# Performance work log

Hardware: AMD Instinct MI355X
Metric: run time of the kernel (lower is better)

## Reference

```python
import jax, jax.numpy as jnp
from jax import lax

D_MODEL = 1024
BATCH = 32
SEQ = 256
DEPTH = 2
DEC_BATCH = 2
DEC_SEQ = 2048
PAST_LEN = 512

GRID_W = 64
HEAD_DIM = 64
NA_HEADS = 8
NA_WIN_R = 8
NA_WIN_C = 16
NA_QC = 16
NA_KC = NA_QC + NA_WIN_C
GQA_HEADS = 8
GQA_KV_HEADS = 2
QKV_WIDTH = 3 * NA_HEADS * HEAD_DIM + (GQA_HEADS + 2 * GQA_KV_HEADS) * HEAD_DIM
ATTN_OUT_WIDTH = (NA_HEADS + GQA_HEADS) * HEAD_DIM
ROPE_BASE = 10000.0
Q_BLOCK = 128
SGU_CHUNK = 128
SGU_GROUPS = 8
SGU_WIDTH = 2 * D_MODEL
FFN_HIDDEN = 2816
N_MOD = 9
N_ATTN_LAYERS = (DEPTH + 1) // 2
N_SGU_LAYERS = DEPTH // 2
EPS = 1e-6
NEG_INF = -1e30


def rms_norm(x, g):
    xf = x.astype(jnp.float32)
    y = xf * lax.rsqrt(jnp.mean(xf * xf, axis=-1, keepdims=True) + EPS)
    return (y * g.astype(jnp.float32)).astype(x.dtype)


def modulation(cond, w, b):
    m = jax.nn.silu(cond) @ w + b
    return m.reshape(cond.shape[0], 1, N_MOD, D_MODEL)


def adaln_input(h, mod, j, g):
    return rms_norm(h, g) * (1 + mod[:, :, 3 * j + 1]) + mod[:, :, 3 * j]


def adaln_gate(mod, j):
    return mod[:, :, 3 * j + 2]


def swiglu(x, w_gu, w_down):
    gate, up = jnp.split(x @ w_gu, 2, axis=-1)
    return (jax.nn.silu(gate) * up) @ w_down


def axial_rope(x):
    T, D = x.shape[1], x.shape[3]
    t = jnp.arange(T)
    half = D // 2
    freqs = ROPE_BASE ** (-jnp.arange(0, half, 2, dtype=jnp.float32) / half)

    def rotate(xa, pos):
        ang = pos.astype(jnp.float32)[:, None] * freqs[None, :]
        cos = jnp.cos(ang)[None, :, None, :]
        sin = jnp.sin(ang)[None, :, None, :]
        x1, x2 = jnp.split(xa.astype(jnp.float32), 2, axis=-1)
        return jnp.concatenate([x1 * cos - x2 * sin, x1 * sin + x2 * cos], axis=-1)

    out = jnp.concatenate([rotate(x[..., :half], t // GRID_W), rotate(x[..., half:], t % GRID_W)], axis=-1)
    return out.astype(x.dtype)


def attn_project(xn, w_in, na_q_g, na_k_g, gqa_q_g, gqa_k_g):
    B, S, _ = xn.shape
    na_w = NA_HEADS * HEAD_DIM
    q_w = GQA_HEADS * HEAD_DIM
    kv_w = GQA_KV_HEADS * HEAD_DIM
    splits = [na_w, 2 * na_w, 3 * na_w, 3 * na_w + q_w, 3 * na_w + q_w + kv_w]
    qa, ka, va, qb, kb, vb = jnp.split(xn @ w_in, splits, axis=-1)
    heads = lambda t: t.reshape(B, S, -1, HEAD_DIM)
    return (rms_norm(heads(qa), na_q_g), rms_norm(heads(ka), na_k_g), heads(va),
            rms_norm(heads(qb), gqa_q_g), rms_norm(heads(kb), gqa_k_g), heads(vb))


def dense_attention(q, k, v):
    B, S, Hq, D = q.shape
    Hk = k.shape[2]
    G = Hq // Hk
    nb = S // Q_BLOCK
    qb = (q * D ** -0.5).reshape(B, nb, Q_BLOCK, Hk, G, D).transpose(1, 0, 2, 3, 4, 5)

    def block(qblk):
        s = jnp.einsum('bqkgd,bskd->bkgqs', qblk, k).astype(jnp.float32)
        p = jax.nn.softmax(s, axis=-1).astype(v.dtype)
        return jnp.einsum('bkgqs,bskd->bqkgd', p, v)

    o = lax.map(block, qb)
    return o.transpose(1, 0, 2, 3, 4, 5).reshape(B, S, Hq, D)


def neighbourhood_attention(q, k, v, ctx_k, ctx_v, rpb):
    B, T, H, D = q.shape
    rows = T // GRID_W
    wr = min(NA_WIN_R, rows)
    ncb = GRID_W // NA_QC
    r = jnp.arange(rows)
    row_idx = jnp.clip(r - wr // 2, 0, rows - wr)[:, None] + jnp.arange(wr)[None, :]
    cb = jnp.arange(ncb)
    col_idx = jnp.clip(cb * NA_QC - NA_WIN_C // 2, 0, GRID_W - NA_KC)[:, None] + jnp.arange(NA_KC)[None, :]
    q_col = cb[:, None] * NA_QC + jnp.arange(NA_QC)[None, :]
    win_start = jnp.clip(q_col - NA_WIN_C // 2, 0, GRID_W - NA_WIN_C)
    kc = col_idx[:, None, :]
    ws = win_start[:, :, None]
    col_ok = (kc >= ws) & (kc < ws + NA_WIN_C)
    dr = row_idx - r[:, None] + NA_WIN_R - 1
    dc = jnp.clip(kc - q_col[:, :, None] + NA_WIN_C - 1, 0, 2 * NA_WIN_C - 2)
    bias = rpb[:, dr[:, None, None, :, None], dc[None, :, :, None, :]]
    bias = jnp.where(col_ok[None, None, :, :, None, :], bias.astype(jnp.float32), NEG_INF)
    n_loc = wr * NA_KC
    bias = bias.reshape(H, rows, ncb, NA_QC, n_loc).transpose(1, 2, 0, 3, 4)

    qg = (q * D ** -0.5).reshape(B, rows, ncb, NA_QC, H, D)
    kg = k.reshape(B, rows, GRID_W, H, D)
    vg = v.reshape(B, rows, GRID_W, H, D)
    ri = row_idx[:, None, :, None]
    ci = col_idx[None, :, None, :]
    kb = kg[:, ri, ci].reshape(B, rows, ncb, n_loc, H, D)
    vb = vg[:, ri, ci].reshape(B, rows, ncb, n_loc, H, D)
    s_loc = jnp.einsum('brnqhd,brnkhd->brnhqk', qg, kb).astype(jnp.float32) + bias[None]
    s_ctx = jnp.einsum('brnqhd,blhd->brnhql', qg, ctx_k).astype(jnp.float32)
    p = jax.nn.softmax(jnp.concatenate([s_loc, s_ctx], axis=-1), axis=-1).astype(v.dtype)
    o = (jnp.einsum('brnhqk,brnkhd->brnqhd', p[..., :n_loc], vb)
         + jnp.einsum('brnhql,blhd->brnqhd', p[..., n_loc:], ctx_v))
    return o.reshape(B, T, H, D)


def merge_heads(oa, ob, w_out):
    B, S = oa.shape[0], oa.shape[1]
    return jnp.concatenate([oa.reshape(B, S, -1), ob.reshape(B, S, -1)], axis=-1) @ w_out


def sgu_mixer(xn, w_in, v_g, w_s, b_s, w_out):
    B, S, _ = xn.shape
    u, v = jnp.split(jax.nn.gelu(xn @ w_in, approximate=False), 2, axis=-1)
    v = rms_norm(v, v_g)
    nc = S // SGU_CHUNK
    gw = SGU_WIDTH // SGU_GROUPS
    vg = v.reshape(B, nc, SGU_CHUNK, SGU_GROUPS, gw)
    sv = jnp.einsum('gts,bcsgd->bctgd', w_s, vg) + b_s.T[None, None, :, :, None]
    gated = u.reshape(B, nc, SGU_CHUNK, SGU_GROUPS, gw) * sv
    return gated.reshape(B, S, SGU_WIDTH) @ w_out


def setup_inputs(seed: int = 0) -> dict:
    key = jax.random.key(seed)
    ks = jax.random.split(key, 27)
    nrm = lambda k, shape, scale: jax.random.normal(k, shape, jnp.float32) * scale
    D = D_MODEL
    return {
        'x_prompt': nrm(ks[0], (BATCH, SEQ, D), 1.0),
        'x_sample': nrm(ks[1], (DEC_BATCH, DEC_SEQ, D), 1.0),
        'cache_na_k': nrm(ks[2], (DEC_BATCH, N_ATTN_LAYERS, PAST_LEN, NA_HEADS, HEAD_DIM), 1.0),
        'cache_na_v': nrm(ks[3], (DEC_BATCH, N_ATTN_LAYERS, PAST_LEN, NA_HEADS, HEAD_DIM), 1.0),
        'cache_gqa_k': nrm(ks[4], (DEC_BATCH, N_ATTN_LAYERS, PAST_LEN, GQA_KV_HEADS, HEAD_DIM), 1.0),
        'cache_gqa_v': nrm(ks[5], (DEC_BATCH, N_ATTN_LAYERS, PAST_LEN, GQA_KV_HEADS, HEAD_DIM), 1.0),
        'c': nrm(ks[6], (DEC_BATCH, D), 1.0),
        'c_ctx': nrm(ks[7], (D,), 1.0),
        'norm_g': 1.0 + nrm(ks[8], (DEPTH, 3, D), 0.1),
        'mod_w': nrm(ks[9], (DEPTH, D, N_MOD * D), 0.5 * D ** -0.5),
        'mod_b': nrm(ks[10], (DEPTH, N_MOD * D), 0.01),
        'ffn1_w_gu': nrm(ks[11], (DEPTH, D, 2 * FFN_HIDDEN), D ** -0.5),
        'ffn1_w_down': nrm(ks[12], (DEPTH, FFN_HIDDEN, D), FFN_HIDDEN ** -0.5),
        'ffn2_w_gu': nrm(ks[13], (DEPTH, D, 2 * FFN_HIDDEN), D ** -0.5),
        'ffn2_w_down': nrm(ks[14], (DEPTH, FFN_HIDDEN, D), FFN_HIDDEN ** -0.5),
        'attn_w_in': nrm(ks[15], (N_ATTN_LAYERS, D, QKV_WIDTH), D ** -0.5),
        'attn_w_out': nrm(ks[16], (N_ATTN_LAYERS, ATTN_OUT_WIDTH, D), ATTN_OUT_WIDTH ** -0.5),
        'na_q_g': 1.0 + nrm(ks[17], (N_ATTN_LAYERS, HEAD_DIM), 0.1),
        'na_k_g': 1.0 + nrm(ks[18], (N_ATTN_LAYERS, HEAD_DIM), 0.1),
        'na_rpb': nrm(ks[19], (N_ATTN_LAYERS, NA_HEADS, 2 * NA_WIN_R - 1, 2 * NA_WIN_C - 1), 0.1),
        'gqa_q_g': 1.0 + nrm(ks[20], (N_ATTN_LAYERS, HEAD_DIM), 0.1),
        'gqa_k_g': 1.0 + nrm(ks[21], (N_ATTN_LAYERS, HEAD_DIM), 0.1),
        'sgu_w_in': nrm(ks[22], (N_SGU_LAYERS, D, 2 * SGU_WIDTH), D ** -0.5),
        'sgu_v_g': 1.0 + nrm(ks[23], (N_SGU_LAYERS, SGU_WIDTH), 0.1),
        'sgu_w_s': nrm(ks[24], (N_SGU_LAYERS, SGU_GROUPS, SGU_CHUNK, SGU_CHUNK), 0.5 * SGU_CHUNK ** -0.5),
        'sgu_b_s': 1.0 + nrm(ks[25], (N_SGU_LAYERS, SGU_GROUPS, SGU_CHUNK), 0.1),
        'sgu_w_out': nrm(ks[26], (N_SGU_LAYERS, SGU_WIDTH, D), SGU_WIDTH ** -0.5),
    }


def reference(x_prompt, x_sample, cache_na_k, cache_na_v, cache_gqa_k, cache_gqa_v, c, c_ctx,
              norm_g, mod_w, mod_b, ffn1_w_gu, ffn1_w_down, ffn2_w_gu, ffn2_w_down,
              attn_w_in, attn_w_out, na_q_g, na_k_g, na_rpb, gqa_q_g, gqa_k_g,
              sgu_w_in, sgu_v_g, sgu_w_s, sgu_b_s, sgu_w_out):
    hp = x_prompt
    hs = x_sample
    na_k_list, na_v_list, gqa_k_list, gqa_v_list = [], [], [], []
    for i in range(DEPTH):
        m_ctx = modulation(c_ctx[None, :], mod_w[i], mod_b[i])
        m_lat = modulation(c, mod_w[i], mod_b[i])

        hp = hp + 0.5 * adaln_gate(m_ctx, 0) * swiglu(adaln_input(hp, m_ctx, 0, norm_g[i, 0]), ffn1_w_gu[i], ffn1_w_down[i])
        hs = hs + 0.5 * adaln_gate(m_lat, 0) * swiglu(adaln_input(hs, m_lat, 0, norm_g[i, 0]), ffn1_w_gu[i], ffn1_w_down[i])

        xp = adaln_input(hp, m_ctx, 1, norm_g[i, 1])
        xs = adaln_input(hs, m_lat, 1, norm_g[i, 1])
        if i % 2 == 0:
            e = i // 2
# ... rest of the reference not shown
```

## Files before the change

### kernel.hip

```cpp
#include <hip/hip_runtime.h>
#include <hip/hip_cooperative_groups.h>
#include <cstdio>
#include <cstdint>
namespace cg = cooperative_groups;

#define LAS __attribute__((address_space(3)))
#define DI __device__ __forceinline__
typedef unsigned short bf16_t;
typedef short bf16x8 __attribute__((ext_vector_type(8)));
typedef float f32x4 __attribute__((ext_vector_type(4)));
typedef float f32x2 __attribute__((ext_vector_type(2)));
typedef float f32x16 __attribute__((ext_vector_type(16)));
typedef unsigned u32x4 __attribute__((ext_vector_type(4)));
typedef unsigned u32x2 __attribute__((ext_vector_type(2)));
typedef __bf16 bf16x2_t __attribute__((ext_vector_type(2)));

constexpr int D = 1024, MTOK = 12288, MP = 8192, FH = 2816, NMOD = 9216;
constexpr float LOG2E = 1.4426950408889634f;
constexpr float EPS = 1e-6f;
constexpr size_t O_NAK = 12582912, O_NAV = 16777216, O_GK = 20971520, O_GV = 22020096;
constexpr size_t MiB = 1u << 20;
constexpr size_t WS_CTL = 0, CTL_BYTES = 704 * 1024;
constexpr size_t WS_RSS = 131072;
constexpr size_t WS_SW = 5 * MiB;
constexpr int SW_QKV = 4 * 3 * 5632, SW_SGU = SW_QKV + 3 * 2560;
constexpr size_t WS_GTAB = 768 * 1024;
constexpr size_t WS_MOD = 448 * 1024;
constexpr size_t WS_KCNA = 2 * MiB, WS_VCNAT = 3 * MiB, WS_KCG = 4 * MiB, WS_VCGT = 4 * MiB + 256 * 1024;
constexpr size_t WS_W = 8 * MiB, FFN_STRIDE = 17301504, FFN_DOWN = 11 * MiB;
constexpr size_t WS_WQK = 74 * MiB, WS_WV = WS_WQK + 3670016, WS_WO = 79 * MiB, WS_WSI = 81 * MiB, WS_WSO = 89 * MiB;
constexpr size_t WS_XN = 96 * MiB;
constexpr size_t WS_R = 120 * MiB;
constexpr size_t R_HID = 0;
constexpr size_t R_QNA = 0, R_KNA = 12 * MiB, R_QG = 24 * MiB, R_KG = 36 * MiB, R_VT = 40 * MiB, R_AO = 58 * MiB;
constexpr size_t R_U = 0, R_VTS = 48 * MiB;
constexpr size_t WS_END = 216 * MiB;
constexpr int LDS_BYTES = 135168;

struct Params { const float* in[27]; float* out; unsigned char* ws; int ph_lo, ph_hi, rep_ph, rep_n; };

DI unsigned pk2(float lo, float hi) { f32x2 v = {lo, hi}; bf16x2_t b = __builtin_convertvector(v, bf16x2_t); return __builtin_bit_cast(unsigned, b); }
DI float bf2f(unsigned short b) { return __builtin_bit_cast(float, (unsigned)b << 16); }
template <int CTRL> DI float dppf(float v) { return __builtin_bit_cast(float, __builtin_amdgcn_update_dpp(0, __builtin_bit_cast(int, v), CTRL, 0xf, 0xf, true)); }
DI float row16_sum(float v) { v += dppf<0xB1>(v); v += dppf<0x4E>(v); v += dppf<0x124>(v); v += dppf<0x128>(v); return v; }
DI float xor16_sum(float v) { const unsigned b = __builtin_bit_cast(unsigned, v); auto r = __builtin_amdgcn_permlane16_swap(b, b, false, false); return __builtin_bit_cast(float, (unsigned)r[0]) + __builtin_bit_cast(float, (unsigned)r[1]); }
DI float xor32_sum(float v) { const unsigned b = __builtin_bit_cast(unsigned, v); auto r = __builtin_amdgcn_permlane32_swap(b, b, false, false); return __builtin_bit_cast(float, (unsigned)r[0]) + __builtin_bit_cast(float, (unsigned)r[1]); }
DI float xor32_max(float v) { const unsigned b = __builtin_bit_cast(unsigned, v); auto r = __builtin_amdgcn_permlane32_swap(b, b, false, false); return fmaxf(__builtin_bit_cast(float, (unsigned)r[0]), __builtin_bit_cast(float, (unsigned)r[1])); }
DI float wave_sum(float v) { return xor32_sum(xor16_sum(row16_sum(v))); }
DI f32x4 quad_transpose(f32x4 v, int q) {
    const bool odd = q & 1, hi2 = q & 2;
    { const float s0 = odd ? v[0] : v[1], s1 = odd ? v[2] : v[3]; const float r0 = dppf<0xB1>(s0), r1 = dppf<0xB1>(s1);
      if (!odd) { v[1] = r0; v[3] = r1; } else { v[0] = r0; v[2] = r1; } }
    { const float s0 = hi2 ? v[0] : v[2], s1 = hi2 ? v[1] : v[3]; const float r0 = dppf<0x4E>(s0), r1 = dppf<0x4E>(s1);
      if (!hi2) { v[2] = r0; v[3] = r1; } else { v[0] = r0; v[1] = r1; } }
    return v;
}
DI float silu_f(float x) { return x * __builtin_amdgcn_rcpf(1.f + __builtin_amdgcn_exp2f(-x * LOG2E)); }
DI f32x2 gelu_pk(f32x2 v) {
    const f32x2 av = __builtin_elementwise_abs(v), d = av * 0.2316418882f + 1.0f;
    f32x2 t; t.x = __builtin_amdgcn_rcpf(d.x); t.y = __builtin_amdgcn_rcpf(d.y);
    f32x2 q = t * 0.5307027145f + (-0.7265760135f); q = q * t + 0.7107068705f; q = q * t + (-0.142248368f); q = q * t + 0.127414796f; q = q * t;
    const f32x2 s = (v * v) * (-0.72134752044f);
    f32x2 e; e.x = __builtin_amdgcn_exp2f(s.x); e.y = __builtin_amdgcn_exp2f(s.y);
    const f32x2 m = v * (q * e), r = v - m;
    f32x2 o; o.x = v.x < 0.f ? m.x : r.x; o.y = v.y < 0.f ? m.y : r.y; return o;
}
DI f32x4 gelu4(f32x4 v) { f32x2 a = gelu_pk((f32x2){v[0], v[1]}), b = gelu_pk((f32x2){v[2], v[3]}); return (f32x4){a.x, a.y, b.x, b.y}; }

namespace pg8 {
constexpr int BM = 256, BK = 64, HALF = 128, HTB = HALF * BK * 2, NXCD = 8, WGM = 8;
DI int lds_byte(int r, int c) { const int st = (r >> 4) * 2 + (c >> 5), rr = r & 15, cc = c & 31, ob = rr * 64 + cc * 2; return st * 1024 + (ob ^ (((ob >> 9) & 1) << 5)); }
DI void stage_rc(int b, int& R, int& C) { const int st = b / 1024, sb = b % 1024, swz = sb ^ (((sb >> 9) & 1) << 5); R = (st >> 1) * 16 + swz / 64; C = (st & 1) * 32 + (swz % 64) / 2; }
DI int perm32(int rho) { const int n = rho >> 4, i = rho & 15; return 8 * (i >> 2) + 4 * n + (i & 3); }

struct Unit { const char* a; const char* b; int pm, pn, kind; };
struct GemmDesc { const char* A; const char* B; int nM, nN, pmoff, pnoff; };
struct Sched2 {
    GemmDesc g0, g1; int nwg0, nwg, G, c; size_t tstep;
    DI void init(const GemmDesc& a, const GemmDesc& b, int K, int G_, int c_) { g0 = a; g1 = b; nwg0 = a.nM * a.nN; nwg = nwg0 + b.nM * b.nN; G = G_; c = c_; tstep = (size_t)BM * K * 2; }
    DI bool next(int i, Unit& u) const {
        const long L = (long)i * G + c; if (L >= nwg) return false;
        int wgid = (int)L;
        if ((G & 7) == 0) { const int q = nwg / NXCD, r = nwg % NXCD, xcd = wgid % NXCD, off = wgid / NXCD; wgid = (xcd < r ? xcd * (q + 1) : r * (q + 1) + (xcd - r) * q) + off; }
        const bool k1 = wgid >= nwg0; if (k1) wgid -= nwg0;
        const int nM = k1 ? g1.nM : g0.nM, nN = k1 ? g1.nN : g0.nN;
        const int nig = WGM * nN, gid = wgid / nig, fm = gid * WGM, gsz = (nM - fm) < WGM ? (nM - fm) : WGM;
        const int lpm = fm + ((wgid % nig) % gsz), lpn = (wgid % nig) / gsz; u.kind = k1 ? 1 : 0;
        u.a = (k1 ? g1.A : g0.A) + (size_t)lpm * tstep; u.b = (k1 ? g1.B : g0.B) + (size_t)lpn * tstep;
        u.pm = lpm + (k1 ? g1.pmoff : g0.pmoff); u.pn = lpn + (k1 ? g1.pnoff : g0.pnoff);
        return true;
    }
};

template <class Epi, class Sched>
DI void gemm_phase(LAS unsigned char* lds, const int tid, const int K, const Sched& S, const Epi& E) {
    const int wid = __builtin_amdgcn_readfirstlane(tid >> 6), lane = tid & 63, wr = wid >> 2, wc = wid & 3, fr = lane & 15, fq = lane >> 4;
    const int nt = K / BK;
    unsigned voffA[2], voffB[2];
#pragma unroll
    for (int i = 0; i < 2; ++i) { int R, C; stage_rc(tid * 16 + i * 8192, R, C); const int Rb = Epi::PERM ? ((R & ~31) + perm32(R & 31)) : R;
        voffA[i] = (unsigned)(R * K + C) * 2u; voffB[i] = (unsigned)(Rb * K + C) * 2u; }
    const size_t kstep = (size_t)(BK * 2);
    const size_t hstep = (size_t)HALF * K * 2;
    const unsigned ldsw = (unsigned)wid * 1024u;
    const int aoff = lds_byte(wr * 64 + fr, fq * 8), boff = lds_byte(wc * 32 + fr, fq * 8);
#define PG8_SA(b, h) (((b) * 2 + (h)) * HTB)
#define PG8_SB(b, h) ((4 + (b) * 2 + (h)) * HTB)
#define PG8_STAGE(bufoff, gbase, voff) do { _Pragma("unroll") for (int _i = 0; _i < 2; ++_i) \
        __builtin_amdgcn_global_load_lds((const unsigned*)((const char*)(gbase) + (voff)[_i]), (LAS unsigned*)(lds + (bufoff) + ldsw + _i * 8192), 16, 0, 0); } while (0)
#define PG8_LDA(dst, b, h) do { _Pragma("unroll") for (int m = 0; m < 4; ++m) _Pragma("unroll") for (int k = 0; k < 2; ++k) dst[m][k] = *(const LAS bf16x8*)(lds + PG8_SA(b, h) + aoff + m * 2048 + k * 1024); } while (0)
#define PG8_LDB(dst, b, h) do { _Pragma("unroll") for (int n = 0; n < 2; ++n) _Pragma("unroll") for (int k = 0; k < 2; ++k) dst[n][k] = *(const LAS bf16x8*)(lds + PG8_SB(b, h) + boff + n * 2048 + k * 1024); } while (0)
#define PG8_MMA(ai, bj, At, Bt) do { __builtin_amdgcn_s_setprio(1); _Pragma("unroll") for (int m = 0; m < 4; ++m) _Pragma("unroll") for (int n = 0; n < 2; ++n) _Pragma("unroll") for (int k = 0; k < 2; ++k) \
        acc[ai][bj][m][n] = __builtin_amdgcn_mfma_f32_16x16x32_bf16(Bt[n][k], At[m][k], acc[ai][bj][m][n], 0, 0, 0); __builtin_amdgcn_s_setprio(0); } while (0)
#define PG8_WAIT_V(n) asm volatile("s_waitcnt vmcnt(" #n ")" ::: "memory")
#define PG8_WAIT_L(n) asm volatile("s_waitcnt lgkmcnt(" #n ")" ::: "memory")
#define PG8_BAR __builtin_amdgcn_s_barrier()
#define PG8_SCHED __builtin_amdgcn_sched_barrier(0)
    Unit cur, nxt; int ui = 0;
    if (!S.next(0, cur)) return;
    f32x4 acc[2][2][4][2];
#pragma unroll
    for (int a = 0; a < 2; ++a)
#pragma unroll
        for (int b = 0; b < 2; ++b)
#pragma unroll
            for (int m = 0; m < 4; ++m)
#pragma unroll
                for (int n = 0; n < 2; ++n) acc[a][b][m][n] = (f32x4){0.f, 0.f, 0.f, 0.f};
    bf16x8 At[4][2], B0[2][2], B1[2][2];
    const char* cA = cur.a; const char* cB = cur.b;
    PG8_STAGE(PG8_SB(0, 0), cB, voffB); PG8_STAGE(PG8_SB(0, 1), cB + hstep, voffB); PG8_STAGE(PG8_SA(0, 0), cA, voffA); PG8_STAGE(PG8_SA(0, 1), cA + hstep, voffA);
    if (wr == 1) PG8_BAR;
    PG8_WAIT_V(2); PG8_BAR;
    PG8_STAGE(PG8_SB(1, 0), cB + kstep, voffB); PG8_STAGE(PG8_SA(1, 0), cA + kstep, voffA); PG8_STAGE(PG8_SB(1, 1), cB + hstep + kstep, voffB);
    PG8_WAIT_V(6); PG8_BAR;
    for (;;) {
        const bool has_next = S.next(ui + 1, nxt);
        const char* nA = has_next ? nxt.a : cA; const char* nB = has_next ? nxt.b : cB;
        for (int t = 0; t < nt; t += 2) {
// ... 144 lines not shown
            const int cond = u.pm < 32 ? 0 : 1 + ((u.pm - 32) >> 3);
            f32x4 sv[2][2];
#pragma unroll
            for (int bj = 0; bj < 2; ++bj)
#pragma unroll
                for (int n = 0; n < 2; ++n) sv[bj][n] = *(const f32x4*)(sw + cond * 2560 + u.pn * 256 + bj * 128 + wc * 32 + 16 * n + 4 * fq);
            float rs8[8];
#pragma unroll
            for (int it = 0; it < 8; ++it) rs8[it] = rss[u.pm * 256 + (it >> 2) * 128 + wr * 64 + (it & 3) * 16 + fr];
            float freq[4];
#pragma unroll
            for (int i = 0; i < 4; ++i) freq[i] = __builtin_amdgcn_exp2f(-(float)(4 * fq + i) * (0.0625f * 13.287712379549449f));
#pragma unroll
            for (int ai = 0; ai < 2; ++ai)
#pragma unroll
                for (int m = 0; m < 4; ++m) {
                    const int row = u.pm * 256 + ai * 128 + wr * 64 + m * 16 + fr;
                    f32x4 y[2][2]; float ss = 0.f; const float rin = rsqrtf(rs8[ai * 4 + m] * (1.f / D) + EPS);
#pragma unroll
                    for (int bj = 0; bj < 2; ++bj)
#pragma unroll
                        for (int n = 0; n < 2; ++n) { y[bj][n] = acc[ai][bj][m][n] * rin + sv[bj][n]; const f32x4 x = y[bj][n]; ss += (x[0] * x[0] + x[1] * x[1]) + (x[2] * x[2] + x[3] * x[3]); }
                    ss = xor32_sum(xor16_sum(ss));
                    const float rstd = rsqrtf(ss * (1.f / 64.f) + EPS);
#pragma unroll
                    for (int bj = 0; bj < 2; ++bj)
#pragma unroll
                        for (int n = 0; n < 2; ++n) y[bj][n] = y[bj][n] * rstd * gv[bj][n];
                    if (rope) {
                        const int t = (row - MP) & 2047;
#pragma unroll
                        for (int bj = 0; bj < 2; ++bj) {
                            const float pos = (float)(bj == 0 ? (t >> 6) : (t & 63));
#pragma unroll
                            for (int i = 0; i < 4; ++i) {
                                const float ang = pos * freq[i]; const float sn = __sinf(ang), cs = __cosf(ang);
                                const float x1 = y[bj][0][i], x2 = y[bj][1][i];
                                y[bj][0][i] = x1 * cs - x2 * sn; y[bj][1][i] = x1 * sn + x2 * cs;
                            }
                        }
                    }
                    if (u.pm < 32 && (type == 1 || type == 3)) {
                        const size_t oo = (type == 1 ? O_NAK + (size_t)row * 512 : O_GK + (size_t)row * 128) + h * 64;
                        float* o = out + oo;
#pragma unroll
                        for (int bj = 0; bj < 2; ++bj)
#pragma unroll
                            for (int n = 0; n < 2; ++n) *(f32x4*)(o + 32 * bj + 16 * n + 4 * fq) = y[bj][n];
                    }
                    bf16_t* dp = dst + (size_t)row * 64 + 4 * fq;
#pragma unroll
                    for (int bj = 0; bj < 2; ++bj)
#pragma unroll
                        for (int n = 0; n < 2; ++n) { const f32x4 v = y[bj][n] * qs; u32x2 w; w.x = pk2(v[0], v[1]); w.y = pk2(v[2], v[3]); *(u32x2*)(dp + 32 * bj + 16 * n) = w; }
                    __builtin_amdgcn_sched_barrier(0);
                }
        } else {
            const int condt = u.pn < 32 ? 0 : 1 + ((u.pn - 32) >> 3);
            f32x4 rt[2][2]; float sw8[8];
#pragma unroll
            for (int bj = 0; bj < 2; ++bj)
#pragma unroll
                for (int n = 0; n < 2; ++n) { const f32x4 q4 = *(const f32x4*)(rss + u.pn * 256 + bj * 128 + wc * 32 + 16 * n + 4 * fq);
#pragma unroll
                    for (int i = 0; i < 4; ++i) rt[bj][n][i] = rsqrtf(q4[i] * (1.f / D) + EPS); }
#pragma unroll
            for (int it = 0; it < 8; ++it) { const int dv = u.pm * 256 + (it >> 2) * 128 + wr * 64 + (it & 3) * 16 + fr; sw8[it] = sw[condt * 2560 + 1792 + (dv < 768 ? dv : 0)]; }
#pragma unroll
            for (int ai = 0; ai < 2; ++ai)
#pragma unroll
                for (int m = 0; m < 4; ++m) {
                    const int dv = u.pm * 256 + ai * 128 + wr * 64 + m * 16 + fr;
                    if (dv < 640) {
                        const float swv = sw8[ai * 4 + m];
#pragma unroll
                        for (int bj = 0; bj < 2; ++bj)
#pragma unroll
                            for (int n = 0; n < 2; ++n) {
                                const int tok0 = u.pn * 256 + bj * 128 + wc * 32 + 16 * n + 4 * fq;
                                const f32x4 v = acc[ai][bj][m][n] * rt[bj][n] + swv;
                                u32x2 w; w.x = pk2(v[0], v[1]); w.y = pk2(v[2], v[3]);
                                *(u32x2*)(vt + (size_t)dv * MTOK + tok0) = w;
                                if (u.pn < 32) {
                                    const int q = fr & 3; const f32x4 w4 = quad_transpose(v, q); const int dvb = dv - q;
                                    if (dv < 512) *(f32x4*)(out + O_NAV + (size_t)(tok0 + q) * 512 + dvb) = w4;
                                    else *(f32x4*)(out + O_GV + (size_t)(tok0 + q) * 128 + (dvb - 512)) = w4;
                                }
                            }
                    }
                    __builtin_amdgcn_sched_barrier(0);
                }
        }
    }
};
struct EpiSGU {
    static constexpr bool PERM = true, KWAIT = false; bf16_t* U; bf16_t* VTS; float* rowss; const float* rss; const float* sw;
    DI void operator()(const f32x4 (&acc)[2][2][4][2], const pg8::Unit& u, int wr, int wc, int fr, int fq) const {
        asm volatile("" : "+v"(fr), "+v"(fq));
        const int r0 = u.pm * 256 + wr * 64 + fr, c0 = u.pn * 256 + wc * 32 + 8 * fq;
        bf16_t* base = u.kind ? VTS : U; const size_t ld = u.kind ? (size_t)MTOK : (size_t)2048;
        const int condc = u.kind ? (u.pn < 32 ? 0 : 1 + ((u.pn - 32) >> 3)) : (u.pm < 32 ? 0 : 1 + ((u.pm - 32) >> 3));
        f32x4 cs[2][2];
#pragma unroll
        for (int bj = 0; bj < 2; ++bj)
#pragma unroll
            for (int n = 0; n < 2; ++n) {
                if (u.kind == 0) cs[bj][n] = *(const f32x4*)(sw + condc * 4096 + c0 + bj * 128 + 4 * n);
                else { const f32x4 q4 = *(const f32x4*)(rss + c0 + bj * 128 + 4 * n);
#pragma unroll
                    for (int i = 0; i < 4; ++i) cs[bj][n][i] = rsqrtf(q4[i] * (1.f / D) + EPS); }
            }
        f32x4 sq[2][2];
#pragma unroll
        for (int bj = 0; bj < 2; ++bj)
#pragma unroll
            for (int n = 0; n < 2; ++n) sq[bj][n] = (f32x4){0.f, 0.f, 0.f, 0.f};
        float rs8[8];
#pragma unroll
        for (int it = 0; it < 8; ++it) { const int row = r0 + (it >> 2) * 128 + (it & 3) * 16; rs8[it] = u.kind ? sw[condc * 4096 + 2048 + row] : rss[row]; }
#pragma unroll
        for (int ai = 0; ai < 2; ++ai)
#pragma unroll
            for (int m = 0; m < 4; ++m) {
                const int row = r0 + ai * 128 + m * 16;
                const float rsc = u.kind ? rs8[ai * 4 + m] : rsqrtf(rs8[ai * 4 + m] * (1.f / D) + EPS);
                bf16_t* rowp = base + (size_t)row * ld + c0;
#pragma unroll
                for (int bj = 0; bj < 2; ++bj) {
                    const f32x4 x0 = u.kind ? acc[ai][bj][m][0] * cs[bj][0] + rsc : acc[ai][bj][m][0] * rsc + cs[bj][0];
                    const f32x4 x1 = u.kind ? acc[ai][bj][m][1] * cs[bj][1] + rsc : acc[ai][bj][m][1] * rsc + cs[bj][1];
                    const f32x4 a = gelu4(x0), b = gelu4(x1);
                    sq[bj][0] += a * a; sq[bj][1] += b * b;
                    u32x4 w; w.x = pk2(a[0], a[1]); w.y = pk2(a[2], a[3]); w.z = pk2(b[0], b[1]); w.w = pk2(b[2], b[3]); *(u32x4*)(rowp + bj * 128) = w; }
                __builtin_amdgcn_sched_barrier(0);
            }
        if (u.kind) {
#pragma unroll
            for (int bj = 0; bj < 2; ++bj)
#pragma unroll
                for (int n = 0; n < 2; ++n)
#pragma unroll
                    for (int i = 0; i < 4; ++i) {
                        float s = sq[bj][n][i];
                        s = row16_sum(s);
                        if (fr == 0) atomicAdd(rowss + c0 + bj * 128 + 4 * n + i, s);
                    }
        }
    }
};

struct TItem { const float* src; bf16_t* dst0; bf16_t* dst1; int ldw, Kd; };
DI void titem_load(const TItem& t, int lane, float (&v)[64]) {
#pragma unroll
    for (int i = 0; i < 64; ++i) v[i] = t.src[(size_t)i * t.ldw + lane];
}
DI void titem_finish(const TItem& t, LAS float* scr, int lane, const float (&v)[64]) {
#pragma unroll
    for (int i = 0; i < 64; ++i) scr[i * 65 + lane] = v[i];
    asm volatile("s_waitcnt lgkmcnt(0)" ::: "memory");
    const int c = lane & 7;
#pragma unroll
    for (int j = 0; j < 8; ++j) { const int n = (lane >> 3) + 8 * j; const LAS float* s = scr + (8 * c) * 65 + n;
        u32x4 o; o.x = pk2(s[0 * 65], s[1 * 65]); o.y = pk2(s[2 * 65], s[3 * 65]); o.z = pk2(s[4 * 65], s[5 * 65]); o.w = pk2(s[6 * 65], s[7 * 65]);
        bf16_t* d = (j < 4 ? t.dst0 + (size_t)n * t.Kd : t.dst1 + (size_t)(n - 32) * t.Kd) + 8 * c;
        *(u32x4*)d = o; }
    asm volatile("s_waitcnt lgkmcnt(0)" ::: "memory");
}
DI void convert_list(const Params& p, unsigned char* ws, LAS unsigned char* lds, int mask, int gw, int ngw, int wid, int lane) {
    LAS float* scr = (LAS float*)(lds + wid * 16640);
// ... 180 lines not shown
        const int ns = T.nsteps;
        u32x4 pa, pb, pc, pd; at_gload(T, 0, tid, pc, pd); at_gload(T, 1, tid, pa, pb);
        bf16x8 qf[4];
#pragma unroll
        for (int ks = 0; ks < 4; ++ks) qf[ks] = *(const bf16x8*)(q + r32 * 64 + ks * 16 + hi * 8);
        at_lstore(lds, 0, tid, pc, pd);
        float mrun = -1e30f, lrun = 0.f; f32x16 o0, o1;
#pragma unroll
        for (int i = 0; i < 16; ++i) { o0[i] = 0.f; o1[i] = 0.f; }
        __syncthreads();
        for (int u = 0; u < ns; ++u) {
            if (u + 1 < ns) at_lstore(lds, (u + 1) & 1, tid, pa, pb);
            if (u + 2 < ns) at_gload(T, u + 2, tid, pa, pb);
            bool active = true; const bool local = (T.type == 2 && u >= 8); int kr = 0;
            if (local) { kr = T.urow0 + (u - 8); active = (kr >= row0) && (kr < row0 + 8); }
            if (active) {
                const LAS unsigned char* kb = lds + AT_KBUF + (u & 1) * 64 * AT_ROW + r32 * AT_ROW + hi * 16;
                const LAS unsigned char* vb = lds + AT_VBUF + (u & 1) * 64 * AT_ROW + r32 * AT_ROW + hi * 16;
                f32x16 st[2];
#pragma unroll
                for (int h2 = 0; h2 < 2; ++h2) {
                    bf16x8 kf[4];
#pragma unroll
                    for (int ks = 0; ks < 4; ++ks) kf[ks] = *(const LAS bf16x8*)(kb + h2 * 32 * AT_ROW + ks * 32);
#pragma unroll
                    for (int i = 0; i < 16; ++i) st[h2][i] = 0.f;
#pragma unroll
                    for (int ks = 0; ks < 4; ++ks) st[h2] = MFMA32(kf[ks], qf[ks], st[h2]);
                }
                if (local) {
                    const int dr = kr - r + 7; const int qc = 32 * cblk + r32; const int wsq = min(max(qc - 8, 0), 48);
#pragma unroll
                    for (int h2 = 0; h2 < 2; ++h2) {
                        const int base = dr * 31 + 15 - qc + 32 * h2 + 4 * hi;
#pragma unroll
                        for (int i = 0; i < 16; ++i) { const int ko = (i & 3) + 8 * (i >> 2); const int kc = 32 * h2 + 4 * hi + ko; const bool ok = (kc >= wsq) && (kc < wsq + 16);
                            const float bias = rpb_l[ok ? base + ko : 0]; st[h2][i] = ok ? st[h2][i] + bias : -1e30f; }
                    }
                }
                float mx = fmaxf(fmaxf(st[0][0], st[0][1]), fmaxf(st[1][0], st[1][1]));
#pragma unroll
                for (int i = 2; i < 16; i += 2) mx = fmaxf(mx, fmaxf(fmaxf(st[0][i], st[0][i + 1]), fmaxf(st[1][i], st[1][i + 1])));
                mx = xor32_max(mx);
                if (__any(mx > mrun)) {
                    const float mnew = fmaxf(mrun, mx), alpha = __builtin_amdgcn_exp2f(mrun - mnew); mrun = mnew;
                    lrun *= alpha;
#pragma unroll
                    for (int i = 0; i < 16; ++i) { o0[i] *= alpha; o1[i] *= alpha; }
                }
                float ps0 = 0.f, ps1 = 0.f;
#pragma unroll
                for (int i = 0; i < 16; ++i) { st[0][i] = __builtin_amdgcn_exp2f(st[0][i] - mrun); ps0 += st[0][i]; st[1][i] = __builtin_amdgcn_exp2f(st[1][i] - mrun); ps1 += st[1][i]; }
                lrun += ps0 + ps1;
#pragma unroll
                for (int h2 = 0; h2 < 2; ++h2) {
                    u32x4 p0, p1;
                    p0.x = pk2(st[h2][0], st[h2][1]); p0.y = pk2(st[h2][2], st[h2][3]); p0.z = pk2(st[h2][4], st[h2][5]); p0.w = pk2(st[h2][6], st[h2][7]);
                    p1.x = pk2(st[h2][8], st[h2][9]); p1.y = pk2(st[h2][10], st[h2][11]); p1.z = pk2(st[h2][12], st[h2][13]); p1.w = pk2(st[h2][14], st[h2][15]);
                    const bf16x8 pf0 = __builtin_bit_cast(bf16x8, p0), pf1 = __builtin_bit_cast(bf16x8, p1);
                    bf16x8 vf[4];
#pragma unroll
                    for (int db = 0; db < 2; ++db)
#pragma unroll
                        for (int s = 0; s < 2; ++s) vf[db * 2 + s] = *(const LAS bf16x8*)(vb + db * 32 * AT_ROW + h2 * 64 + s * 32);
                    o0 = MFMA32(vf[0], pf0, o0); o0 = MFMA32(vf[1], pf1, o0);
                    o1 = MFMA32(vf[2], pf0, o1); o1 = MFMA32(vf[3], pf1, o1);
                }
            }
            __syncthreads();
        }
        lrun = xor32_sum(lrun);
        const float inv = 1.f / lrun;
        bf16_t* op = o + (size_t)r32 * D + 4 * hi;
#pragma unroll
        for (int gq = 0; gq < 4; ++gq) {
            u32x2 w0, w1;
            w0.x = pk2(o0[4 * gq] * inv, o0[4 * gq + 1] * inv); w0.y = pk2(o0[4 * gq + 2] * inv, o0[4 * gq + 3] * inv);
            w1.x = pk2(o1[4 * gq] * inv, o1[4 * gq + 1] * inv); w1.y = pk2(o1[4 * gq + 2] * inv, o1[4 * gq + 3] * inv);
            *(u32x2*)(op + 8 * gq) = w0; *(u32x2*)(op + 32 + 8 * gq) = w1;
        }
    }
}

DI void spatial_phase(const Params& p, unsigned char* ws, int wid, int lane, int cb, int G) {
    unsigned char* R = ws + WS_R;
    bf16_t* U = (bf16_t*)(R + R_U); const bf16_t* VTS = (const bf16_t*)(R + R_VTS);
    const float* rowss = (const float*)(ws + WS_CTL + 4096);
    const float* Ws = p.in[24]; const float* bs = p.in[25]; const float* vg = p.in[23];
    const int r32 = lane & 31, hi = lane >> 5, tb = wid & 3, dh = wid >> 2;
    for (int unit = cb; unit < 768; unit += G) {
        const int c = unit >> 3, g = unit & 7;
        bf16x8 bfr[8];
        const float* wsr = Ws + ((size_t)g * 128 + 32 * tb + r32) * 128;
#pragma unroll
        for (int ks = 0; ks < 8; ++ks) { const int s0 = 16 * ks + 8 * hi;
            const f32x4 w0 = *(const f32x4*)(wsr + s0), w1 = *(const f32x4*)(wsr + s0 + 4);
            const f32x4 q0 = *(const f32x4*)(rowss + 128 * c + s0), q1 = *(const f32x4*)(rowss + 128 * c + s0 + 4);
            f32x4 r0, r1;
#pragma unroll
            for (int i = 0; i < 4; ++i) { r0[i] = rsqrtf(q0[i] * (1.f / 2048.f) + EPS); r1[i] = rsqrtf(q1[i] * (1.f / 2048.f) + EPS); }
            u32x4 w; w.x = pk2(w0[0] * r0[0], w0[1] * r0[1]); w.y = pk2(w0[2] * r0[2], w0[3] * r0[3]); w.z = pk2(w1[0] * r1[0], w1[1] * r1[1]); w.w = pk2(w1[2] * r1[2], w1[3] * r1[3]);
            bfr[ks] = __builtin_bit_cast(bf16x8, w); }
        const int t = 128 * c + 32 * tb + r32; const float bias = bs[g * 128 + 32 * tb + r32];
#pragma unroll 1
        for (int db = 0; db < 4; ++db) {
            f32x16 acc;
#pragma unroll
            for (int i = 0; i < 16; ++i) acc[i] = 0.f;
            const bf16_t* vrow = VTS + (size_t)(256 * g + 128 * dh + 32 * db + r32) * MTOK + 128 * c + 8 * hi;
#pragma unroll
            for (int ks = 0; ks < 8; ++ks) { const bf16x8 a = *(const bf16x8*)(vrow + 16 * ks); acc = MFMA32(a, bfr[ks], acc); }
#pragma unroll
            for (int gq = 0; gq < 4; ++gq) { const int d = 256 * g + 128 * dh + 32 * db + 8 * gq + 4 * hi;
                const f32x4 vg4 = *(const f32x4*)(vg + d); bf16_t* up = U + (size_t)t * 2048 + d; const u32x2 uu = *(const u32x2*)up;
                const float u0 = bf2f((unsigned short)(uu.x & 0xffffu)), u1 = bf2f((unsigned short)(uu.x >> 16)), u2 = bf2f((unsigned short)(uu.y & 0xffffu)), u3 = bf2f((unsigned short)(uu.y >> 16));
                u32x2 w; w.x = pk2(u0 * (acc[4 * gq] * vg4[0] + bias), u1 * (acc[4 * gq + 1] * vg4[1] + bias)); w.y = pk2(u2 * (acc[4 * gq + 2] * vg4[2] + bias), u3 * (acc[4 * gq + 3] * vg4[3] + bias));
                *(u32x2*)up = w; }
        }
    }
}

#define XB_TMO      128
#define XB_XCNT(j)  (256  + 64 * (j))
#define XB_XSUB(j)  (1280 + 64 * (j))
#define XB_XGEN(j)  (2304 + 64 * (j))
#define XB_TOP      3328
#define XB_TOPGEN   3392
#define XCD_BAR_WORDS 3456
#define XB_SPIN_CAP (1u << 18)
DI unsigned xb_ld(unsigned* p)              { return __hip_atomic_load(p, __ATOMIC_RELAXED, __HIP_MEMORY_SCOPE_AGENT); }
DI unsigned xb_add(unsigned* p, unsigned v) { return __hip_atomic_fetch_add(p, v, __ATOMIC_RELAXED, __HIP_MEMORY_SCOPE_AGENT); }
DI unsigned xb_xcc_id() { return (unsigned)__builtin_amdgcn_s_getreg((3 << 11) | 20) & 0xFu; }
#define XB_SPIN(cond, bar) do { unsigned _sp = 0; while (cond) { __builtin_amdgcn_s_sleep(1); \
    if ((++_sp & 255u) == 0u) { if (xb_ld(&(bar)[XB_TMO])) break; if (_sp > XB_SPIN_CAP) { atomicAdd(&(bar)[XB_TMO], 1u); break; } } } } while (0)
struct XcdBarrier { unsigned* bar; unsigned x; volatile LAS unsigned* st; };
DI XcdBarrier xcd_barrier_post(unsigned* bar, volatile LAS unsigned* st, int tid) {
    XcdBarrier b; b.bar = bar; b.x = xb_xcc_id(); b.st = st;
    if (tid == 0) (void)xb_add(&bar[XB_XCNT(b.x)], 1u);
    return b;
}
DI void xcd_barrier_complete(unsigned* bar, unsigned x, unsigned& nloc, unsigned& nx) {
    const unsigned G = gridDim.x * gridDim.y * gridDim.z;
    unsigned sum, cnt, mine, sp = 0u;
    for (;;) {
        sum = 0u; cnt = 0u; mine = 0u;
#pragma unroll
        for (unsigned j = 0; j < 16; ++j) { const unsigned c = xb_ld(&bar[XB_XCNT(j)]); sum += c; cnt += (c > 0u) ? 1u : 0u; mine = (j == x) ? c : mine; }
        if (sum == G) break;
        __builtin_amdgcn_s_sleep(1);
        if ((++sp & 255u) == 0u) { if (xb_ld(&bar[XB_TMO])) break; if (sp > XB_SPIN_CAP) { atomicAdd(&bar[XB_TMO], 1u); break; } }
    }
    nloc = mine > 0u ? mine : 1u; nx = cnt > 0u ? cnt : 1u;
}
DI void xcd_barrier(const XcdBarrier& b, int tid) {
    asm volatile("s_waitcnt vmcnt(0)" ::: "memory");
    __syncthreads();
    if (tid == 0) {
        unsigned* bar = b.bar;
        __builtin_amdgcn_s_waitcnt(0);
        unsigned nloc = b.st[0], nx = b.st[1];
        if (nloc == 0u) { xcd_barrier_complete(bar, b.x, nloc, nx); b.st[0] = nloc; b.st[1] = nx; }
        const unsigned old = xb_add(&bar[XB_XSUB(b.x)], 1u);
        const unsigned gen = old / nloc;
        if (old + 1u == (gen + 1u) * nloc) {
            __builtin_amdgcn_fence(__ATOMIC_RELEASE, "agent");
            asm volatile("s_waitcnt vmcnt(0)" ::: "memory");
            const unsigned og = xb_add(&bar[XB_TOP], 1u);
            const unsigned tg = og / nx;
            if (og + 1u == (tg + 1u) * nx) xb_add(&bar[XB_TOPGEN], 1u);
            else XB_SPIN(xb_ld(&bar[XB_TOPGEN]) == tg, bar);
            __builtin_amdgcn_fence(__ATOMIC_ACQUIRE, "agent");
            xb_add(&bar[XB_XGEN(b.x)], 1u);
            asm volatile("s_waitcnt vmcnt(0)" ::: "memory");
        } else {
            XB_SPIN(xb_ld(&bar[XB_XGEN(b.x)]) == gen, bar);
            __builtin_amdgcn_fence(__ATOMIC_ACQUIRE, "agent");
            asm volatile("s_waitcnt vmcnt(0)" ::: "memory");
        }
    }
    __syncthreads();
}

__global__ void __launch_bounds__(512, 2) mega_fwd(Params p) {
    extern __shared__ __attribute__((aligned(16))) unsigned char lds_raw[];
    LAS unsigned char* lds = (LAS unsigned char*)lds_raw;
    volatile LAS unsigned* misc = (volatile LAS unsigned*)(lds + LDS_BYTES - 64);
    const int wave_s = __builtin_amdgcn_readfirstlane((int)threadIdx.x >> 6);
    { const int t0 = wave_s * 64 + (int)__lane_id(); if (t0 < 4) misc[t0] = 0u; }
    __syncthreads();
    XcdBarrier bar = xcd_barrier_post((unsigned*)(p.ws + WS_CTL + 65536), misc, wave_s * 64 + (int)__lane_id());
    for (int ph = p.ph_lo; ph < p.ph_hi; ++ph) {
      const int nrep = (ph == p.rep_ph) ? p.rep_n : 1;
      for (int rep = 0; rep < nrep; ++rep) {
        int wv_ = wave_s; asm volatile("" : "+s"(wv_)); int lid_; asm volatile("v_mbcnt_lo_u32_b32 %0, -1, 0\n\tv_mbcnt_hi_u32_b32 %0, -1, %0" : "=&v"(lid_)); int tid = wv_ * 64 + lid_;
        int cb = blockIdx.x; asm volatile("" : "+s"(cb));
        int G = gridDim.x; asm volatile("" : "+s"(G));
        size_t wz = 0; asm volatile("" : "+s"(wz)); unsigned char* ws = p.ws + wz;
        const int lane = tid & 63, wid = __builtin_amdgcn_readfirstlane(tid >> 6);
        const int gw = cb * 8 + wid, ngw = G * 8;
        const bf16_t* XN = (const bf16_t*)(ws + WS_XN);
        const float* mod = (const float*)(ws + WS_MOD);
        float* rssb = (float*)(ws + WS_CTL + WS_RSS); const float* swb = (const float*)(ws + WS_SW);
        const bool tailmode = G >= 224;
        unsigned* tailcnt = (unsigned*)(ws + WS_CTL + 57344);
        if (ph == 0) prep_phase(p, ws, lds, tid, wid, lane, cb, G);
        else if (ph == 1) phase1(p, ws, gw, ngw, lane);
        else {
            const int l = (ph - 2) / 7, r = (ph - 2) % 7;
            if (r == 0 || r == 5) {
                const int f = (r == 5) ? 1 : 0, mi = l * 2 + f, ni = l * 3 + (f ? 2 : 0);
                const char* Wg = (const char*)(ws + WS_W + (size_t)mi * FFN_STRIDE);
                pg8::GemmDesc g0{(const char*)XN, Wg, tailmode ? 32 : 48, 22, 0, 0}, g1{(const char*)XN + (size_t)32 * 256 * D * 2, Wg, tailmode ? 16 : 0, tailmode ? 20 : 0, 32, 0};
                pg8::Sched2 S; S.init(g0, g1, D, G, cb);
                EpiGU E{(bf16_t*)(ws + WS_R + R_HID), rssb + ni * MTOK, swb + mi * 3 * 5632};
                pg8::gemm_phase<EpiGU, pg8::Sched2>(lds, tid, D, S, E);
            } else if (r == 1 || r == 6 || r == 4) {
                const char* A; const char* B; int K, jdx, nl, nj; float w;
                if (r == 4) { jdx = 1; w = 1.f; nl = l; nj = 2; if (l == 0) { A = (const char*)(ws + WS_R + R_AO); B = (const char*)(ws + WS_WO); K = 1024; } else { A = (const char*)(ws + WS_R + R_U); B = (const char*)(ws + WS_WSO); K = 2048; } }
                else { const int f = (r == 6) ? 1 : 0, mi = l * 2 + f; jdx = f ? 2 : 0; w = 0.5f; A = (const char*)(ws + WS_R + R_HID); B = (const char*)(ws + WS_W + (size_t)mi * FFN_STRIDE + FFN_DOWN); K = FH;
                       if (f == 0) { nl = l; nj = 1; } else { nl = l + 1; nj = 0; } }
                pg8::GemmDesc g0{A, B, 48, 4, 0, 0}, g1{nullptr, nullptr, 0, 0, 0, 0};
                pg8::Sched2 S; S.init(g0, g1, K, G, cb);
                const int ffn = (r == 4) ? -1 : l * 2 + ((r == 6) ? 1 : 0);
                EpiRes E{p.out, mod, p.in[8], ws, p.in[0], p.in[1], l, 3 * jdx + 2, nl < 2 ? nl * 3 + nj : -1, (tailmode && ffn >= 0) ? tailcnt + ffn * 256 : nullptr};
                pg8::gemm_phase<EpiRes, pg8::Sched2>(lds, tid, K, S, E);
                if (cb >= 192 && G > 192) {
                    int lid2; asm volatile("v_mbcnt_lo_u32_b32 %0, -1, 0\n\tv_mbcnt_hi_u32_b32 %0, -1, %0" : "=&v"(lid2)); int tid2 = wv_ * 64 + lid2;
                    if (tailmode && ffn >= 0 && cb < 224) {
                        const char* Wg = (const char*)(ws + WS_W + (size_t)ffn * FFN_STRIDE);
                        pg8::GemmDesc t0{(const char*)XN + (size_t)32 * 256 * D * 2, Wg + (size_t)20 * 256 * D * 2, 16, 2, 32, 20}, t1{nullptr, nullptr, 0, 0, 0, 0};
                        pg8::Sched2 ST; ST.init(t0, t1, D, 32, cb - 192);
                        EpiGU EG{(bf16_t*)(ws + WS_R + R_HID), rssb + (l * 3 + ((r == 6) ? 2 : 0)) * MTOK, swb + ffn * 3 * 5632};
                        pg8::gemm_phase<EpiGU, pg8::Sched2>(lds, tid2, D, ST, EG);
                        pg8::Unit tu; ST.next(0, tu);
                        asm volatile("s_waitcnt vmcnt(0)" ::: "memory"); __syncthreads();
                        asm volatile("v_mbcnt_lo_u32_b32 %0, -1, 0\n\tv_mbcnt_hi_u32_b32 %0, -1, %0" : "=&v"(lid2)); tid2 = wv_ * 64 + lid2;
                        if (tid2 == 0) { __builtin_amdgcn_fence(__ATOMIC_RELEASE, "agent"); asm volatile("s_waitcnt vmcnt(0)" ::: "memory");
                                        __hip_atomic_fetch_add(tailcnt + ffn * 256 + (tu.pm - 32) * 16, 1u, __ATOMIC_RELAXED, __HIP_MEMORY_SCOPE_AGENT); }
                        __syncthreads();
                    }
                    const int igw = (cb - 192) * 8 + wid, ingw = (G - 192) * 8;
                    if (ph == 3) { conv_caches(p, ws, (cb - 192) * 512 + tid2, (G - 192) * 512); convert_list(p, ws, lds, (1 << 1) | (1 << 5) | (1 << 9), igw, ingw, wid, lid2); }
                    else if (ph == 6) { mod_gemv(p, ws, lds, 1, 2, igw, ingw, tid2, lid2); convert_list(p, ws, lds, (1 << 2), igw, ingw, wid, lid2); sw_rows(p, ws, (1 << 1), igw, ingw, lid2); }
                    else if (ph == 8) { convert_list(p, ws, lds, (1 << 6) | (1 << 10), igw, ingw, wid, lid2); sw_rows(p, ws, (1 << 2), igw, ingw, lid2); }
                    else if (ph == 10) { convert_list(p, ws, lds, (1 << 3) | (1 << 7) | (1 << 11), igw, ingw, wid, lid2); sw_rows(p, ws, (1 << 6), igw, ingw, lid2); }
                    else if (ph == 13) sw_rows(p, ws, (1 << 3), igw, ingw, lid2);
                }
            } else if (r == 2) {
                if (l == 0) {
                    pg8::GemmDesc g0{(const char*)XN, (const char*)(ws + WS_WQK), 48, 7, 0, 0}, g1{(const char*)(ws + WS_WV), (const char*)XN, 3, 48, 0, 0};
                    pg8::Sched2 S; S.init(g0, g1, D, G, cb);
                    unsigned char* R = ws + WS_R;
                    EpiQKV E{(bf16_t*)(R + R_QNA), (bf16_t*)(R + R_VT), p.out, (const float*)(ws + WS_GTAB), rssb + 1 * MTOK, swb + SW_QKV};
                    pg8::gemm_phase<EpiQKV, pg8::Sched2>(lds, tid, D, S, E);
                } else {
                    pg8::GemmDesc g0{(const char*)XN, (const char*)(ws + WS_WSI), 48, 8, 0, 0}, g1{(const char*)(ws + WS_WSI + (size_t)2048 * D * 2), (const char*)XN, 8, 48, 0, 0};
                    pg8::Sched2 S; S.init(g0, g1, D, G, cb);
                    EpiSGU E{(bf16_t*)(ws + WS_R + R_U), (bf16_t*)(ws + WS_R + R_VTS), (float*)(ws + WS_CTL + 4096), rssb + 4 * MTOK, swb + SW_SGU};
                    pg8::gemm_phase<EpiSGU, pg8::Sched2>(lds, tid, D, S, E);
                }
            } else {
                if (l == 0) attn_phase(p, ws, lds, tid, wid, lane, rep); else spatial_phase(p, ws, wid, lane, cb, G);
            }
        }
        if (ph + 1 < p.ph_hi || rep + 1 < nrep) {
            { XcdBarrier b2 = bar; size_t bz = 0; asm volatile("" : "+s"(bz)); b2.bar = bar.bar + bz; xcd_barrier(b2, tid); }
        }
      }
    }
}

extern "C" void kernel_launch(void* const* d_in, const int* in_sizes, int n_in, void* d_out, int out_size, void* d_ws, size_t ws_size, hipStream_t stream) {
    static int grid = 0;
    if (grid == 0) {
        if (n_in != 27 || ws_size < WS_END) { fprintf(stderr, "kernel_launch: unexpected n_in %d / ws_size %zu\n", n_in, ws_size); grid = -1; return; }
        int dev = 0, cus = 0, per_cu = 0;
        (void)hipGetDevice(&dev);
        (void)hipDeviceGetAttribute(&cus, hipDeviceAttributeMultiprocessorCount, dev);
        if (hipFuncSetAttribute((const void*)mega_fwd, hipFuncAttributeMaxDynamicSharedMemorySize, LDS_BYTES) != hipSuccess) { fprintf(stderr, "kernel_launch: hipFuncSetAttribute failed\n"); grid = -1; return; }
        if (hipOccupancyMaxActiveBlocksPerMultiprocessor(&per_cu, (const void*)mega_fwd, 512, LDS_BYTES) != hipSuccess || per_cu < 1) { fprintf(stderr, "kernel_launch: occupancy query says %d\n", per_cu); grid = -1; (void)hipGetLastError(); return; }
        grid = cus;
    }
    if (grid < 0) return;
    (void)hipMemsetAsync((char*)d_ws + WS_CTL, 0, CTL_BYTES, stream);
    Params p{};
    for (int i = 0; i < 27; ++i) p.in[i] = (const float*)d_in[i];
    p.out = (float*)d_out; p.ws = (unsigned char*)d_ws; p.ph_lo = 0; p.ph_hi = 16; p.rep_ph = -1; p.rep_n = 1;
    void* args[] = {&p};
    hipError_t e = hipLaunchCooperativeKernel((const void*)mega_fwd, dim3(grid), dim3(512), args, LDS_BYTES, stream);
    if (e != hipSuccess) fprintf(stderr, "cooperative launch failed: %s (grid %d)\n", hipGetErrorString(e), grid);
}
```

Before: 1.383 ms.

## Stage SGU spatial V tile through LDS and prefetch U, simplify V cache stores

The spatial gating phase now loads each unit's 256x128 VTS tile with coalesced 16-byte global loads, stages it in padded LDS, and feeds the MFMAs from LDS instead of strided per-lane global reads. It also prefetches all U values and gate vectors up front and fully unrolls the db loop, which raises register pressure. Separately, the QKV epilogue drops the DPP quad transpose and writes the V cache outputs with scalar strided stores, trading shuffle work for less coalesced global writes.

Measured after the change: 1.357 ms. No clear change (-1.9%).

```diff
diff --git a/kernel.hip b/kernel.hip
--- a/kernel.hip
+++ b/kernel.hip
@@ -47,14 +47,6 @@
 DI float xor32_sum(float v) { const unsigned b = __builtin_bit_cast(unsigned, v); auto r = __builtin_amdgcn_permlane32_swap(b, b, false, false); return __builtin_bit_cast(float, (unsigned)r[0]) + __builtin_bit_cast(float, (unsigned)r[1]); }
 DI float xor32_max(float v) { const unsigned b = __builtin_bit_cast(unsigned, v); auto r = __builtin_amdgcn_permlane32_swap(b, b, false, false); return fmaxf(__builtin_bit_cast(float, (unsigned)r[0]), __builtin_bit_cast(float, (unsigned)r[1])); }
 DI float wave_sum(float v) { return xor32_sum(xor16_sum(row16_sum(v))); }
-DI f32x4 quad_transpose(f32x4 v, int q) {
-    const bool odd = q & 1, hi2 = q & 2;
-    { const float s0 = odd ? v[0] : v[1], s1 = odd ? v[2] : v[3]; const float r0 = dppf<0xB1>(s0), r1 = dppf<0xB1>(s1);
-      if (!odd) { v[1] = r0; v[3] = r1; } else { v[0] = r0; v[2] = r1; } }
-    { const float s0 = hi2 ? v[0] : v[2], s1 = hi2 ? v[1] : v[3]; const float r0 = dppf<0x4E>(s0), r1 = dppf<0x4E>(s1);
-      if (!hi2) { v[2] = r0; v[3] = r1; } else { v[0] = r0; v[1] = r1; } }
-    return v;
-}
 DI float silu_f(float x) { return x * __builtin_amdgcn_rcpf(1.f + __builtin_amdgcn_exp2f(-x * LOG2E)); }
 DI f32x2 gelu_pk(f32x2 v) {
     const f32x2 av = __builtin_elementwise_abs(v), d = av * 0.2316418882f + 1.0f;
@@ -365,9 +357,8 @@
                                 u32x2 w; w.x = pk2(v[0], v[1]); w.y = pk2(v[2], v[3]);
                                 *(u32x2*)(vt + (size_t)dv * MTOK + tok0) = w;
                                 if (u.pn < 32) {
-                                    const int q = fr & 3; const f32x4 w4 = quad_transpose(v, q); const int dvb = dv - q;
-                                    if (dv < 512) *(f32x4*)(out + O_NAV + (size_t)(tok0 + q) * 512 + dvb) = w4;
-                                    else *(f32x4*)(out + O_GV + (size_t)(tok0 + q) * 128 + (dvb - 512)) = w4;
+                                    if (dv < 512) { float* o = out + O_NAV + (size_t)tok0 * 512 + dv; o[0] = v[0]; o[512] = v[1]; o[1024] = v[2]; o[1536] = v[3]; }
+                                    else { float* o = out + O_GV + (size_t)tok0 * 128 + (dv - 512); o[0] = v[0]; o[128] = v[1]; o[256] = v[2]; o[384] = v[3]; }
                                 }
                             }
                     }
@@ -714,7 +705,7 @@
     }
 }
 
-DI void spatial_phase(const Params& p, unsigned char* ws, int wid, int lane, int cb, int G) {
+DI void spatial_phase(const Params& p, unsigned char* ws, LAS unsigned char* lds, int tid, int wid, int lane, int cb, int G) {
     unsigned char* R = ws + WS_R;
     bf16_t* U = (bf16_t*)(R + R_U); const bf16_t* VTS = (const bf16_t*)(R + R_VTS);
     const float* rowss = (const float*)(ws + WS_CTL + 4096);
@@ -722,6 +713,19 @@
     const int r32 = lane & 31, hi = lane >> 5, tb = wid & 3, dh = wid >> 2;
     for (int unit = cb; unit < 768; unit += G) {
         const int c = unit >> 3, g = unit & 7;
+        const int t = 128 * c + 32 * tb + r32;
+        u32x4 stg[8];
+#pragma unroll
+        for (int j = 0; j < 8; ++j) stg[j] = *(const u32x4*)(VTS + (size_t)(256 * g + (tid >> 4) + 32 * j) * MTOK + 128 * c + (tid & 15) * 8);
+        u32x2 uu[4][4];
+#pragma unroll
+        for (int db = 0; db < 4; ++db)
+#pragma unroll
+            for (int gq = 0; gq < 4; ++gq) uu[db][gq] = *(const u32x2*)(U + (size_t)t * 2048 + 256 * g + 128 * dh + 32 * db + 8 * gq + 4 * hi);
+        __syncthreads();
+#pragma unroll
+        for (int j = 0; j < 8; ++j) *(LAS u32x4*)(lds + ((tid >> 4) + 32 * j) * 272 + (tid & 15) * 16) = stg[j];
+        __syncthreads();
         bf16x8 bfr[8];
         const float* wsr = Ws + ((size_t)g * 128 + 32 * tb + r32) * 128;
 #pragma unroll
@@ -733,20 +737,22 @@
             for (int i = 0; i < 4; ++i) { r0[i] = rsqrtf(q0[i] * (1.f / 2048.f) + EPS); r1[i] = rsqrtf(q1[i] * (1.f / 2048.f) + EPS); }
             u32x4 w; w.x = pk2(w0[0] * r0[0], w0[1] * r0[1]); w.y = pk2(w0[2] * r0[2], w0[3] * r0[3]); w.z = pk2(w1[0] * r1[0], w1[1] * r1[1]); w.w = pk2(w1[2] * r1[2], w1[3] * r1[3]);
             bfr[ks] = __builtin_bit_cast(bf16x8, w); }
-        const int t = 128 * c + 32 * tb + r32; const float bias = bs[g * 128 + 32 * tb + r32];
-#pragma unroll 1
+        const float bias = bs[g * 128 + 32 * tb + r32];
+#pragma unroll
         for (int db = 0; db < 4; ++db) {
+            f32x4 vg4[4];
+#pragma unroll
+            for (int gq = 0; gq < 4; ++gq) vg4[gq] = *(const f32x4*)(vg + 256 * g + 128 * dh + 32 * db + 8 * gq + 4 * hi);
             f32x16 acc;
 #pragma unroll
             for (int i = 0; i < 16; ++i) acc[i] = 0.f;
-            const bf16_t* vrow = VTS + (size_t)(256 * g + 128 * dh + 32 * db + r32) * MTOK + 128 * c + 8 * hi;
-#pragma unroll
-            for (int ks = 0; ks < 8; ++ks) { const bf16x8 a = *(const bf16x8*)(vrow + 16 * ks); acc = MFMA32(a, bfr[ks], acc); }
+#pragma unroll
+            for (int ks = 0; ks < 8; ++ks) { const bf16x8 a = *(const LAS bf16x8*)(lds + (128 * dh + 32 * db + r32) * 272 + (16 * ks + 8 * hi) * 2); acc = MFMA32(a, bfr[ks], acc); }
 #pragma unroll
             for (int gq = 0; gq < 4; ++gq) { const int d = 256 * g + 128 * dh + 32 * db + 8 * gq + 4 * hi;
-                const f32x4 vg4 = *(const f32x4*)(vg + d); bf16_t* up = U + (size_t)t * 2048 + d; const u32x2 uu = *(const u32x2*)up;
-                const float u0 = bf2f((unsigned short)(uu.x & 0xffffu)), u1 = bf2f((unsigned short)(uu.x >> 16)), u2 = bf2f((unsigned short)(uu.y & 0xffffu)), u3 = bf2f((unsigned short)(uu.y >> 16));
-                u32x2 w; w.x = pk2(u0 * (acc[4 * gq] * vg4[0] + bias), u1 * (acc[4 * gq + 1] * vg4[1] + bias)); w.y = pk2(u2 * (acc[4 * gq + 2] * vg4[2] + bias), u3 * (acc[4 * gq + 3] * vg4[3] + bias));
+                bf16_t* up = U + (size_t)t * 2048 + d; const u32x2 u2 = uu[db][gq];
+                const float u0 = bf2f((unsigned short)(u2.x & 0xffffu)), u1 = bf2f((unsigned short)(u2.x >> 16)), u2f = bf2f((unsigned short)(u2.y & 0xffffu)), u3 = bf2f((unsigned short)(u2.y >> 16));
+                u32x2 w; w.x = pk2(u0 * (acc[4 * gq] * vg4[gq][0] + bias), u1 * (acc[4 * gq + 1] * vg4[gq][1] + bias)); w.y = pk2(u2f * (acc[4 * gq + 2] * vg4[gq][2] + bias), u3 * (acc[4 * gq + 3] * vg4[gq][3] + bias));
                 *(u32x2*)up = w; }
         }
     }
@@ -892,7 +898,7 @@
                     pg8::gemm_phase<EpiSGU, pg8::Sched2>(lds, tid, D, S, E);
                 }
             } else {
-                if (l == 0) attn_phase(p, ws, lds, tid, wid, lane, rep); else spatial_phase(p, ws, wid, lane, cb, G);
+                if (l == 0) attn_phase(p, ws, lds, tid, wid, lane, rep); else spatial_phase(p, ws, lds, tid, wid, lane, cb, G);
             }
         }
         if (ph + 1 < p.ph_hi || rep + 1 < nrep) {
```
